# Optimization experiments

Measured on AMD Instinct MI355X. Metric: run time of the kernel, lower is better.

Reference implementation:

```python
import math
import numpy as np
import jax
import jax.numpy as jnp
from jax import lax


D_MODEL = 1024
BATCH = 8
SEQ = 4096
DEPTH = 2

PLE_DIM = 256
GRID_W = 64
BRANCH_W = 512
N_BRANCH = 4
N_IN = 10 * BRANCH_W + N_BRANCH * D_MODEL
NORM_EPS = 1e-6
LRU_BLOCKS = 8
LRU_BLOCK_DIM = BRANCH_W // LRU_BLOCKS
LRU_CONV_W = 4
LRU_C = 8.0
NA_HEADS = 8
NA_HEAD_DIM = BRANCH_W // NA_HEADS
NA_ROWS_MAX = 8
NA_COLS = 16
NA_COL_BLOCKS = GRID_W // NA_COLS
NA_BAND = 2 * NA_COLS
SSM_GROUP = 16
SSM_GROUPS = BRANCH_W // SSM_GROUP
SSM_STATE = 64
POOL_WINDOWS = (2, 4, 8, 16)
POOL_GROUP = BRANCH_W // 4


def rms_norm(x, g):
    x32 = x.astype(jnp.float32)
    y = x32 * lax.rsqrt(jnp.mean(x32 * x32, axis=-1, keepdims=True) + NORM_EPS)
    return (y * g.astype(jnp.float32)).astype(x.dtype)


def _linear_combine(left, right):
    a1, b1 = left
    a2, b2 = right
    return a1 * a2, a2 * b1 + b2


def _complex_combine(left, right):
    a1r, a1i, b1r, b1i = left
    a2r, a2i, b2r, b2i = right
    return (a1r * a2r - a1i * a2i,
            a1r * a2i + a1i * a2r,
            a2r * b1r - a2i * b1i + b2r,
            a2r * b1i + a2i * b1r + b2i)


def _rglru_direction(xc, w_r, b_r, w_i, b_i, lam, reverse):
    bsz, s, w = xc.shape
    xb = xc.reshape(bsz, s, LRU_BLOCKS, LRU_BLOCK_DIM)
    r = jax.nn.sigmoid(jnp.einsum('bsnc,ncd->bsnd', xb, w_r).reshape(bsz, s, w) + b_r)
    gi = jax.nn.sigmoid(jnp.einsum('bsnc,ncd->bsnd', xb, w_i).reshape(bsz, s, w) + b_i)
    log_a = -LRU_C * r * jax.nn.softplus(-lam)
    a = jnp.exp(log_a)
    b = jnp.sqrt(-jnp.expm1(2.0 * log_a)) * (gi * xc)
    _, h = lax.associative_scan(_linear_combine, (a, b), axis=1, reverse=reverse)
    return h


def rglru_mixer(u, conv_w, conv_b, w_r, b_r, w_i, b_i, lam):
    f32 = jnp.float32
    w = u.shape[-1]
    pad_l = LRU_CONV_W // 2
    xc = lax.conv_general_dilated(u.astype(f32), conv_w.astype(f32)[:, None, :], window_strides=(1,),
                                  padding=[(pad_l, LRU_CONV_W - 1 - pad_l)],
                                  dimension_numbers=('NWC', 'WIO', 'NWC'),
                                  feature_group_count=w) + conv_b.astype(f32)
    h_f = _rglru_direction(xc, w_r[0].astype(f32), b_r[0].astype(f32), w_i[0].astype(f32),
                           b_i[0].astype(f32), lam[0].astype(f32), False)
    h_b = _rglru_direction(xc, w_r[1].astype(f32), b_r[1].astype(f32), w_i[1].astype(f32),
                           b_i[1].astype(f32), lam[1].astype(f32), True)
    return h_f + h_b


def neighbourhood_attention(q, k, v, q_gain, k_gain, rpb):
    f32 = jnp.float32
    bsz, s, w = q.shape
    rows = s // GRID_W
    kr = min(NA_ROWS_MAX, rows)
    h, dh = NA_HEADS, NA_HEAD_DIM
    qn = rms_norm(q.reshape(bsz, s, h, dh), q_gain).astype(f32) * (dh ** -0.5)
    kn = rms_norm(k.reshape(bsz, s, h, dh), k_gain).astype(f32)
    qg = qn.reshape(bsz, rows, NA_COL_BLOCKS, NA_COLS, h, dh)
    kg = kn.reshape(bsz, rows, GRID_W, h, dh)
    vg = v.astype(f32).reshape(bsz, rows, GRID_W, h, dh)
    qcol = np.arange(GRID_W).reshape(NA_COL_BLOCKS, NA_COLS)
    band_start = np.clip(qcol[:, 0] - NA_COLS // 2, 0, GRID_W - NA_BAND)
    kcol = band_start[:, None] + np.arange(NA_BAND)
    win_start = np.clip(qcol - NA_COLS // 2, 0, GRID_W - NA_COLS)
    col_mask = ((kcol[:, None, :] >= win_start[:, :, None]) &
                (kcol[:, None, :] < win_start[:, :, None] + NA_COLS))
    dc_idx = np.clip(kcol[:, None, :] - qcol[:, :, None], -(NA_COLS - 1), NA_COLS - 1) + NA_COLS - 1
    rpb32 = rpb.astype(f32)
    mask = jnp.asarray(col_mask)[:, :, None, :]

    def one_row(r):
        rs = jnp.clip(r - kr // 2, 0, rows - kr)
        k_blk = lax.dynamic_slice_in_dim(kg, rs, kr, axis=1)[:, :, kcol]
        v_blk = lax.dynamic_slice_in_dim(vg, rs, kr, axis=1)[:, :, kcol]
        q_r = lax.dynamic_index_in_dim(qg, r, axis=1, keepdims=False)
        sc = jnp.einsum('bjqhd,brjkhd->bhjqrk', q_r, k_blk)
        dr_idx = rs + jnp.arange(kr) - r + NA_ROWS_MAX - 1
        bias = rpb32[:, dr_idx][:, :, dc_idx].transpose(0, 2, 3, 1, 4)
        sc = jnp.where(mask, sc + bias[None], -1e30)
        pr = jax.nn.softmax(sc.reshape(sc.shape[:4] + (kr * NA_BAND,)), axis=-1).reshape(sc.shape)
        return jnp.einsum('bhjqrk,brjkhd->bjqhd', pr, v_blk)

    out = lax.map(one_row, jnp.arange(rows))
    return jnp.moveaxis(out, 0, 1).reshape(bsz, s, w)


def s5_mixer(u, a_re, a_im, log_dt, b_re, b_im, c_re, c_im, d_skip, glu_w, glu_b):
    f32 = jnp.float32
    bsz, s, w = u.shape
    u32 = u.astype(f32)
    ug = u32.reshape(bsz, s, SSM_GROUPS, SSM_GROUP)
    y = u32 * d_skip.astype(f32)
    for d in range(2):
        lr = jnp.minimum(a_re[d].astype(f32), -1e-4)
        li = a_im[d].astype(f32)
        dt = jnp.exp(log_dt[d].astype(f32))[:, None]
        mag = jnp.exp(lr * dt)
        abar_r = mag * jnp.cos(li * dt)
        abar_i = mag * jnp.sin(li * dt)
        nr = abar_r - 1.0
        den = lr * lr + li * li
        fr = ((nr * lr + abar_i * li) / den)[..., None]
        fi = ((abar_i * lr - nr * li) / den)[..., None]
        br_, bi_ = b_re[d].astype(f32), b_im[d].astype(f32)
        bbar_r = fr * br_ - fi * bi_
        bbar_i = fr * bi_ + fi * br_
        bu_r = jnp.einsum('bsgc,gpc->bsgp', ug, bbar_r)
        bu_i = jnp.einsum('bsgc,gpc->bsgp', ug, bbar_i)
        a_r = jnp.broadcast_to(abar_r, (1, s, SSM_GROUPS, SSM_STATE))
        a_i = jnp.broadcast_to(abar_i, (1, s, SSM_GROUPS, SSM_STATE))
        _, _, sr, si = lax.associative_scan(_complex_combine, (a_r, a_i, bu_r, bu_i),
                                            axis=1, reverse=(d == 1))
        yd = (jnp.einsum('bsgp,gcp->bsgc', sr, c_re[d].astype(f32)) -
              jnp.einsum('bsgp,gcp->bsgc', si, c_im[d].astype(f32)))
        y = y + yd.reshape(bsz, s, w)
    yg = jax.nn.gelu(y)
    return yg * jax.nn.sigmoid(yg @ glu_w.astype(f32) + glu_b.astype(f32))


def pool_mixer(u, w_pool, scale):
    f32 = jnp.float32
    bsz, s, w = u.shape
    ug = u.astype(f32).reshape(bsz, s, len(POOL_WINDOWS), POOL_GROUP)
    cs = jnp.pad(jnp.cumsum(ug, axis=1), ((0, 0), (1, 0), (0, 0), (0, 0)))
    t = jnp.arange(s)
    outs = []
    for g, win in enumerate(POOL_WINDOWS):
        lo = jnp.clip(t - win // 2, 0, s)
        hi = jnp.clip(t - win // 2 + win, 0, s)
        cnt = (hi - lo).astype(f32)[None, :, None]
        outs.append((cs[:, hi, g] - cs[:, lo, g]) / cnt - ug[:, :, g])
    pooled = jnp.stack(outs, axis=2)
    mixed = jnp.einsum('bsgc,gcd->bsgd', pooled, w_pool.astype(f32)).reshape(bsz, s, w)
    return mixed * scale.astype(f32)


def setup_inputs(seed: int = 0) -> dict:
    key = jax.random.key(seed)
    k = jax.random.split(key, 32)
    f32 = jnp.float32
    W, G, P, C = BRANCH_W, SSM_GROUPS, SSM_STATE, SSM_GROUP

    def nrm(i, shape, scale):
        return scale * jax.random.normal(k[i], shape, f32)

    u = jax.random.uniform(k[10], (DEPTH, 2, W), f32, minval=0.9, maxval=0.999)
    a0 = u ** (1.0 / LRU_C)
    lam = jnp.log(a0) - jnp.log1p(-a0)
    a_im = jnp.pi * jnp.arange(P, dtype=f32) + nrm(15, (DEPTH, 2, G, P), 0.01)
    log_dt = jax.random.uniform(k[16], (DEPTH, 2, G), f32, minval=math.log(1e-3), maxval=math.log(1e-1))
    return {
        'x': nrm(0, (BATCH, SEQ, D_MODEL), 1.0),
        'p': nrm(1, (DEPTH, BATCH, SEQ, PLE_DIM), 1.0),
        'norm_scale': 1.0 + nrm(2, (DEPTH, D_MODEL), 0.02),
        'w_in': nrm(3, (DEPTH, D_MODEL, N_IN), D_MODEL ** -0.5),
        'lru_conv_w': nrm(4, (DEPTH, LRU_CONV_W, W), LRU_CONV_W ** -0.5),
        'lru_conv_b': nrm(5, (DEPTH, W), 0.01),
        'lru_w_r': nrm(6, (DEPTH, 2, LRU_BLOCKS, LRU_BLOCK_DIM, LRU_BLOCK_DIM), LRU_BLOCK_DIM ** -0.5),
        'lru_b_r': nrm(7, (DEPTH, 2, W), 0.01),
        'lru_w_i': nrm(8, (DEPTH, 2, LRU_BLOCKS, LRU_BLOCK_DIM, LRU_BLOCK_DIM), LRU_BLOCK_DIM ** -0.5),
        'lru_b_i': nrm(9, (DEPTH, 2, W), 0.01),
        'lru_lambda': lam,
        'na_q_gain': 1.0 + nrm(11, (DEPTH, NA_HEAD_DIM), 0.02),
        'na_k_gain': 1.0 + nrm(12, (DEPTH, NA_HEAD_DIM), 0.02),
        'na_rel_bias': nrm(13, (DEPTH, NA_HEADS, 2 * NA_ROWS_MAX - 1, 2 * NA_COLS - 1), 0.02),
        'ssm_a_re': -0.5 + nrm(14, (DEPTH, 2, G, P), 0.01),
        'ssm_a_im': a_im,
        'ssm_log_dt': log_dt,
        'ssm_b_re': nrm(17, (DEPTH, 2, G, P, C), (2 * C) ** -0.5),
        'ssm_b_im': nrm(18, (DEPTH, 2, G, P, C), (2 * C) ** -0.5),
        'ssm_c_re': nrm(19, (DEPTH, 2, G, C, P), P ** -0.5),
        'ssm_c_im': nrm(20, (DEPTH, 2, G, C, P), P ** -0.5),
        'ssm_d': nrm(21, (DEPTH, W), 1.0),
        'ssm_glu_w': nrm(22, (DEPTH, W, W), W ** -0.5),
        'ssm_glu_b': nrm(23, (DEPTH, W), 0.01),
        'pool_w': nrm(24, (DEPTH, len(POOL_WINDOWS), POOL_GROUP, POOL_GROUP), POOL_GROUP ** -0.5),
        'pool_scale': 1.0 + nrm(25, (DEPTH, W), 0.02),
        'w_branch': nrm(26, (DEPTH, N_BRANCH, W, D_MODEL), W ** -0.5),
        'w_out': nrm(27, (DEPTH, D_MODEL, D_MODEL), D_MODEL ** -0.5),
        'ple_proj': nrm(28, (DEPTH, PLE_DIM, D_MODEL), PLE_DIM ** -0.5),
        'ple_gate': nrm(29, (DEPTH, D_MODEL, D_MODEL), D_MODEL ** -0.5),
# ... rest of the reference not shown
```

## Files before the change

kernel.hip:

```cpp
#include <hip/hip_runtime.h>
#include <hip/hip_cooperative_groups.h>
#include <cstdio>
namespace cg = cooperative_groups;

typedef __attribute__((ext_vector_type(8))) short bf16x8;
typedef __attribute__((ext_vector_type(4))) float f32x4;
typedef unsigned short u16;
#define DEVI __device__ __forceinline__

constexpr int T = 32768, NZ = 4608;
constexpr int ZA_X = 0, ZA_G = 512, ZQ = 1024, ZK = 1536, ZV = 2048, ZB_G = 2560, ZC_G = 3072,
              ZD_X = 3584, ZD_G = 4096, ZMRG = 1024, ZYG = 2048;

struct Params {
  const float *x, *p, *norm_scale, *w_in, *conv_w, *conv_b, *w_r, *b_r, *w_i, *b_i, *lam, *q_gain, *k_gain, *rpb,
      *a_re, *a_im, *log_dt, *sb_re, *sb_im, *sc_re, *sc_im, *s_d, *glu_w, *glu_b, *pool_w, *pool_scale, *w_branch,
      *w_out, *ple_proj, *ple_gate;
  float* out;
  u16 *wt_in, *wt_br, *wt_out, *wt_pg, *wt_pp, *wt_glu, *wt_pool, *wt_lr, *wt_li, *hn, *z, *w1, *bg2, *ecar, *ub;
  float *ktab, *lagg, *lcar;
  unsigned* bar;
};

typedef const Params __attribute__((address_space(4)))* KP;
// ... 158 lines not shown
    if constexpr (Epi::CHAIN) keep = E.keep(cur);
    if (!keep)
#pragma unroll
    for (int a = 0; a < 2; ++a)
#pragma unroll
      for (int b = 0; b < 2; ++b)
#pragma unroll
        for (int m = 0; m < 4; ++m)
#pragma unroll
          for (int n = 0; n < 2; ++n) acc[a][b][m][n] = (f32x4){0.f, 0.f, 0.f, 0.f};
    cur = nxt; cA = nA; cB = nB; ++ui;
  }
  PG8_WAIT_V(0);
  if (wr == 0) PG8_BAR;
  PG8_BAR;
#undef PG8_SA
#undef PG8_SB
#undef PG8_STAGE
#undef PG8_LDA
#undef PG8_LDB
#undef PG8_MMA
#undef PG8_WAIT_V
#undef PG8_WAIT_L
#undef PG8_BAR
#undef PG8_SCHED
}
}
typedef f32x4 Acc8[2][2][4][2];
typedef unsigned u32x4 __attribute__((ext_vector_type(4)));
DEVI float lo16(unsigned v) { return __uint_as_float(v << 16); }
DEVI float hi16(unsigned v) { return __uint_as_float(v & 0xffff0000u); }

template <class AF, class BF>
DEVI void mma_loop(f32x4 (&acc)[4][4], int K, AF af, BF bf) {
  for (int k0 = 0; k0 < K; k0 += 32) {
    bf16x8 a[4], b[4];
#pragma unroll
    for (int i = 0; i < 4; ++i) a[i] = af(i, k0);
#pragma unroll
    for (int i = 0; i < 4; ++i) b[i] = bf(i, k0);
#pragma unroll
    for (int i = 0; i < 4; ++i)
#pragma unroll
      for (int j = 0; j < 4; ++j) acc[i][j] = mfma(a[i], b[j], acc[i][j]);
  }
}
DEVI void zero_acc(f32x4 (&acc)[4][4]) {
#pragma unroll
  for (int i = 0; i < 4; ++i)
#pragma unroll
    for (int j = 0; j < 4; ++j) acc[i][j] = f32x4{0.f, 0.f, 0.f, 0.f};
}

DEVI void tconv(const float* src, u16* dst, int nb, int K, int N, int bid, int nblk, float (*tile)[65]) {
  int tx = tidx() & 63, ty = tidx() >> 6;
  int tk = K / 64, tn = N / 64, nt = nb * tk * tn;
  for (int t = bid; t < nt; t += nblk) {
    int mb = t / (tk * tn), r = t % (tk * tn), k0 = (r / tn) * 64, n0 = (r % tn) * 64;
#pragma unroll
    for (int i = 0; i < 8; ++i) tile[ty + 8 * i][tx] = src[((size_t)mb * K + k0 + ty + 8 * i) * N + n0 + tx];
    __syncthreads();
#pragma unroll
    for (int i = 0; i < 8; ++i) dst[((size_t)mb * N + n0 + ty + 8 * i) * K + k0 + tx] = f2bf(tile[tx][ty + 8 * i]);
    __syncthreads();
  }
}

DEVI void ph_wprep(KP P, int bid, int nblk, float (*tile)[65]) {
  tconv(P->w_in, P->wt_in, 2, 1024, 9216, bid, nblk, tile);
  tconv(P->w_branch, P->wt_br, 8, 512, 1024, bid, nblk, tile);
  tconv(P->w_out, P->wt_out, 2, 1024, 1024, bid, nblk, tile);
  tconv(P->ple_gate, P->wt_pg, 2, 1024, 1024, bid, nblk, tile);
  tconv(P->ple_proj, P->wt_pp, 2, 256, 1024, bid, nblk, tile);
  tconv(P->glu_w, P->wt_glu, 2, 512, 512, bid, nblk, tile);
  tconv(P->pool_w, P->wt_pool, 8, 128, 128, bid, nblk, tile);
  tconv(P->w_r, P->wt_lr, 32, 64, 64, bid, nblk, tile);
  tconv(P->w_i, P->wt_li, 32, 64, 64, bid, nblk, tile);
}

DEVI void ph_rmsnorm(KP P, int layer, int bid, int nblk) {
  int lane = tidx() & 63, wave = tidx() >> 6;
  const float* xin = layer == 0 ? P->x : P->out;
  const float4* g4 = reinterpret_cast<const float4*>(P->norm_scale + layer * 1024);
  const int nw = nblk * 8;
  for (int t0 = bid * 8 + wave; t0 < T; t0 += nw * 4) {
    float4 v[4][4];
#pragma unroll
    for (int k = 0; k < 4; ++k) {
      const int t = t0 + k * nw;
      if (t < T) {
        const float4* x4 = reinterpret_cast<const float4*>(xin + (size_t)t * 1024);
#pragma unroll
        for (int i = 0; i < 4; ++i) v[k][i] = x4[lane + 64 * i];
      }
    }
#pragma unroll
    for (int k = 0; k < 4; ++k) {
      const int t = t0 + k * nw;
      if (t < T) {
        float ss = 0.f;
#pragma unroll
        for (int i = 0; i < 4; ++i) ss += v[k][i].x * v[k][i].x + v[k][i].y * v[k][i].y + v[k][i].z * v[k][i].z + v[k][i].w * v[k][i].w;
#pragma unroll
        for (int o = 32; o >= 1; o >>= 1) ss += __shfl_xor(ss, o);
        float rinv = rsqrtf(ss * (1.f / 1024.f) + 1e-6f);
#pragma unroll
        for (int i = 0; i < 4; ++i) {
          float4 g = g4[lane + 64 * i];
          uint2 o;
          o.x = pk2(v[k][i].x * rinv * g.x, v[k][i].y * rinv * g.y);
          o.y = pk2(v[k][i].z * rinv * g.z, v[k][i].w * rinv * g.w);
          *reinterpret_cast<uint2*>(P->hn + (size_t)t * 1024 + (lane + 64 * i) * 4) = o;
        }
      }
    }
  }
}

struct CP { float lr, li, dt, fr, fi; };
DEVI void sincos_rev(float x, float& sn, float& cs) {
  float rev = x * 0.15915494309189535f;
  rev -= rintf(rev);
  sn = __builtin_amdgcn_sinf(rev);
  cs = __builtin_amdgcn_cosf(rev);
}
DEVI CP s5p(KP P, int layer, int d, int g, int p) {
  int i1 = (layer * 2 + d) * 32 + g;
  CP c;
  c.lr = fminf(P->a_re[i1 * 64 + p], -1e-4f);
  c.li = P->a_im[i1 * 64 + p];
  c.dt = expf(P->log_dt[i1]);
  float mag = expf(c.lr * c.dt), sn = sinf(c.li * c.dt), cs = cosf(c.li * c.dt);
  float abr = mag * cs, abi = mag * sn, nr = abr - 1.f, den = c.lr * c.lr + c.li * c.li;
  c.fr = (nr * c.lr + abi * c.li) / den;
  c.fi = (abi * c.lr - nr * c.li) / den;
  return c;
}
DEVI void cpow(const CP& c, float e, float& pr, float& pi) {
  float m = expf(e * c.lr * c.dt), sn, cs;
  sincos_rev(e * c.li * c.dt, sn, cs);
  pr = m * cs;
  pi = m * sn;
}

DEVI void ph_s5pre1(KP P, int layer, int bid, int nblk, LAS unsigned char* lds) {
  int gtid = bid * NT + tidx(), gstride = nblk * NT;
  LAS float* cps = (LAS float*)lds;
  for (int idx = gtid; idx < 32 * 2 * 32 * 16; idx += gstride) {
    int co = idx & 15, tau = (idx >> 4) & 31, d = (idx >> 9) & 1, g = idx >> 10;
    int i1 = (layer * 2 + d) * 32 + g;
    __syncthreads();
    if (tidx() < 64) {
      CP c0 = s5p(P, layer, d, g, tidx());
      LAS float* o = cps + tidx() * 5;
      o[0] = c0.lr; o[1] = c0.li; o[2] = c0.dt; o[3] = c0.fr; o[4] = c0.fi;
    }
    __syncthreads();
    float acc[16];
#pragma unroll
    for (int i = 0; i < 16; ++i) acc[i] = 0.f;
    for (int p = 0; p < 64; ++p) {
      CP c;
      c.lr = cps[p * 5]; c.li = cps[p * 5 + 1]; c.dt = cps[p * 5 + 2]; c.fr = cps[p * 5 + 3]; c.fi = cps[p * 5 + 4];
      float pr, pi;
      cpow(c, (float)tau, pr, pi);
      float cr = P->sc_re[((size_t)i1 * 16 + co) * 64 + p], ci = P->sc_im[((size_t)i1 * 16 + co) * 64 + p];
      float g1r = cr * pr - ci * pi, g1i = cr * pi + ci * pr;
      float gr = g1r * c.fr - g1i * c.fi, gi = g1r * c.fi + g1i * c.fr;
      const float* br = P->sb_re + ((size_t)i1 * 64 + p) * 16;
      const float* bi = P->sb_im + ((size_t)i1 * 64 + p) * 16;
#pragma unroll
      for (int i = 0; i < 16; ++i) acc[i] += gr * br[i] - gi * bi[i];
    }
    float* o = P->ktab + (size_t)idx * 16;
#pragma unroll
    for (int i = 0; i < 16; ++i) o[i] = acc[i];
  }
  for (int idx = gtid; idx < 32 * 2 * 64 * 32; idx += gstride) {
    int i = idx & 31, p = (idx >> 5) & 63, d = (idx >> 11) & 1, g = idx >> 12;
    int i1 = (layer * 2 + d) * 32 + g;
    CP c = s5p(P, layer, d, g, p);
    float pr, pi;
    cpow(c, d == 0 ? (float)(31 - i) : (float)i, pr, pi);
    float qr = pr * c.fr - pi * c.fi, qi = pr * c.fi + pi * c.fr;
    const float* br = P->sb_re + ((size_t)i1 * 64 + p) * 16;
    const float* bi = P->sb_im + ((size_t)i1 * 64 + p) * 16;
    u16* ore = P->w1 + ((size_t)g * 256 + d * 128 + p) * 512 + i * 16;
    u16* oim = ore + (size_t)64 * 512;
#pragma unroll
    for (int ci = 0; ci < 16; ++ci) {
      ore[ci] = f2bf(qr * br[ci] - qi * bi[ci]);
      oim[ci] = f2bf(qr * bi[ci] + qi * br[ci]);
    }
  }
  for (int idx = gtid; idx < 32 * 2 * 32 * 64; idx += gstride) {
    int p = idx & 63, j = (idx >> 6) & 31, d = (idx >> 11) & 1, g = idx >> 12;
    int i1 = (layer * 2 + d) * 32 + g;
// ... 493 lines not shown
    asm volatile(
        "s_waitcnt lgkmcnt(0)\n\t"
        "ds_read_b64_tr_b16 %0, %8\n\t"
        "ds_read_b64_tr_b16 %1, %8 offset:576\n\t"
        "ds_read_b64_tr_b16 %2, %8 offset:32\n\t"
        "ds_read_b64_tr_b16 %3, %8 offset:608\n\t"
        "ds_read_b64_tr_b16 %4, %8 offset:64\n\t"
        "ds_read_b64_tr_b16 %5, %8 offset:640\n\t"
        "ds_read_b64_tr_b16 %6, %8 offset:96\n\t"
        "ds_read_b64_tr_b16 %7, %8 offset:672\n\t"
        "s_waitcnt lgkmcnt(0)"
        : "=&v"(t0), "=&v"(t1), "=&v"(t2), "=&v"(t3), "=&v"(t4), "=&v"(t5), "=&v"(t6), "=&v"(t7)
        : "v"(vr)
        : "memory");
    const bf16x8 pf = __builtin_bit_cast(bf16x8, pfu[s8]);
    oacc[0] = mfma(pf, __builtin_bit_cast(bf16x8, (u32x4_t){t0[0], t0[1], t1[0], t1[1]}), oacc[0]);
    oacc[1] = mfma(pf, __builtin_bit_cast(bf16x8, (u32x4_t){t2[0], t2[1], t3[0], t3[1]}), oacc[1]);
    oacc[2] = mfma(pf, __builtin_bit_cast(bf16x8, (u32x4_t){t4[0], t4[1], t5[0], t5[1]}), oacc[2]);
    oacc[3] = mfma(pf, __builtin_bit_cast(bf16x8, (u32x4_t){t6[0], t6[1], t7[0], t7[1]}), oacc[3]);
  }
#pragma unroll
  for (int j = 0; j < 4; ++j) {
    const float inv = __builtin_amdgcn_rcpf(__shfl(sum, q4 * 4 + j));
    const unsigned t = tb + r * 64 + jb * 16 + q4 * 4 + j;
#pragma unroll
    for (int dt = 0; dt < 4; ++dt) {
      u16* zp = P->z + (t * NZ + ZB_G + h * 64 + dt * 16 + l15);
      *zp = f2bf(oacc[dt][j] * inv * silu(bf2f(gv[j][dt])));
    }
  }
}

struct SchedS5U {
  const char* ub; const char* B; unsigned ldb2; size_t bgs;
  int nPN, nUnits, c, G;
  DEVI bool next(int i, pg8::Unit& u) const {
    const int L = i * G + c;
    if (L >= nUnits) return false;
    u.pn = L % nPN; u.pm = (L / nPN) & 3; u.g = L / (nPN * 4);
    return true;
  }
  DEVI const char* a_base(const pg8::Unit& u) const { return ub + ((size_t)u.g * 1024 + (size_t)u.pm * 256) * 1024; }
  DEVI const char* b_base(const pg8::Unit& u) const { return B + (size_t)u.g * bgs + (size_t)u.pn * 256 * ldb2; }
  DEVI unsigned a_voff(int R, int C) const { return (unsigned)R * 1024u + C * 2; }
  DEVI unsigned b_voff(int R, int C) const { return (unsigned)R * ldb2 + C * 2; }
  DEVI size_t a_kstep() const { return 128; }
  DEVI size_t b_kstep() const { return 128; }
  DEVI size_t a_hstep() const { return (size_t)128 * 1024; }
  DEVI size_t b_hstep() const { return (size_t)128 * ldb2; }
};
struct EpiE {
  static constexpr bool CHAIN = false;
  u16* O;
  DEVI void operator()(const Acc8& acc, const pg8::Unit& u, int wr, int wc, int fr, int fq) const {
    const int row0 = u.g * 1024 + u.pm * 256 + wr * 64 + fr, col0 = wc * 32 + 8 * fq;
#pragma unroll
    for (int ai = 0; ai < 2; ++ai)
#pragma unroll
      for (int m = 0; m < 4; ++m) {
        u16* rowp = O + (size_t)(row0 + ai * 128 + m * 16) * 256 + col0;
#pragma unroll
        for (int bj = 0; bj < 2; ++bj) {
          f32x4 v0 = acc[ai][bj][m][0], v1 = acc[ai][bj][m][1];
          u32x4 o = {pk2(v0[0], v0[1]), pk2(v0[2], v0[3]), pk2(v1[0], v1[1]), pk2(v1[2], v1[3])};
          *(u32x4*)(rowp + bj * 128) = o;
        }
      }
  }
};
DEVI void s5_g1(KP P, int bid, int nblk, LAS unsigned char* lds) {
  SchedS5U S{(const char*)P->ub, (const char*)P->w1, 1024u, (size_t)256 * 512 * 2, 1, 128, bid, nblk};
  EpiE E{P->ecar};
  pg8::gemm_phase<true>(lds, S, E, 512);
}

DEVI void ph_s5_carry(KP P, int layer, int bid, int nblk) {
  for (int idx = bid * NT + tidx(); idx < 8 * 32 * 2 * 64; idx += nblk * NT) {
    int p = idx & 63, d = (idx >> 6) & 1, g = (idx >> 7) & 31, b = idx >> 12;
    CP c = s5p(P, layer, d, g, p);
    float ar, ai;
    cpow(c, 32.f, ar, ai);
    float hr = 0.f, hi = 0.f;
    u16* base = P->ecar + ((size_t)g * 1024 + b * 128) * 256 + d * 128 + p;
    for (int c0 = 0; c0 < 128; c0 += 32) {
      u16 er[32], ei[32];
#pragma unroll
      for (int k = 0; k < 32; ++k) {
        const int cc = d == 0 ? c0 + k : 127 - (c0 + k);
        er[k] = base[(size_t)cc * 256];
        ei[k] = base[(size_t)cc * 256 + 64];
      }
#pragma unroll
      for (int k = 0; k < 32; ++k) {
        const int cc = d == 0 ? c0 + k : 127 - (c0 + k);
        base[(size_t)cc * 256] = f2bf(hr);
        base[(size_t)cc * 256 + 64] = f2bf(hi);
        const float nr = ar * hr - ai * hi + bf2f(er[k]), ni = ar * hi + ai * hr + bf2f(ei[k]);
        hr = nr;
        hi = ni;
      }
    }
  }
}

struct SchedS5C {
  const char* A; const char* B; int c, G;
  DEVI bool next(int i, pg8::Unit& u) const {
    const int L = i * G + c;
    if (L >= 256) return false;
    u.pn = L & 1; u.pm = (L >> 1) & 3; u.g = L >> 3;
    return true;
  }
  DEVI const char* a_base(const pg8::Unit& u) const { return A + ((size_t)u.g * 1024 + u.pm * 256) * 512; }
  DEVI const char* b_base(const pg8::Unit& u) const { return B + ((size_t)u.g * 512 + u.pn * 256) * 1536 + 1024; }
  DEVI unsigned a_voff(int R, int C) const { return (unsigned)R * 512u + C * 2; }
  DEVI unsigned b_voff(int R, int C) const { return (unsigned)R * 1536u + C * 2; }
  DEVI size_t a_kstep() const { return 128; }
  DEVI size_t b_kstep() const { return 128; }
  DEVI size_t a_hstep() const { return (size_t)128 * 512; }
  DEVI size_t b_hstep() const { return (size_t)128 * 1536; }
};
template <bool SECOND>
struct EpiYg {
  static constexpr bool CHAIN = false;
  u16* z; const u16* ub; const float* dsk;
  DEVI void operator()(const Acc8& acc, const pg8::Unit& u, int wr, int wc, int fr, int fq) const {
    const int m0 = u.pm * 256 + wr * 64 + fr, n00 = u.pn * 256 + wc * 32 + 8 * fq;
#pragma unroll
    for (int ai = 0; ai < 2; ++ai)
#pragma unroll
      for (int bj = 0; bj < 2; ++bj) {
        const int n0 = n00 + bj * 128;
        const int ch = u.g * 16 + (n0 & 15);
        f32x4 d0, d1;
        if (SECOND) { d0 = *(const f32x4*)(dsk + ch); d1 = *(const f32x4*)(dsk + ch + 4); }
#pragma unroll
        for (int mh = 0; mh < 2; ++mh) {
          u32x4 pp[2], uu[2];
          u16* yp[2];
#pragma unroll
          for (int mm = 0; mm < 2; ++mm) {
            const int m = mh * 2 + mm;
            const unsigned t = (unsigned)(m0 + ai * 128 + m * 16) * 32u + (n0 >> 4);
            yp[mm] = z + (t * NZ + ZYG + ch);
            if (SECOND) {
              pp[mm] = *(const u32x4*)yp[mm];
              uu[mm] = *(const u32x4*)(ub + (((unsigned)u.g * T + t) * 16u + (n0 & 15)));
            }
          }
#pragma unroll
          for (int mm = 0; mm < 2; ++mm) {
            const int m = mh * 2 + mm;
            f32x4 v0 = acc[ai][bj][m][0], v1 = acc[ai][bj][m][1];
            float v[8] = {v0[0], v0[1], v0[2], v0[3], v1[0], v1[1], v1[2], v1[3]};
            if (SECOND) {
              float dd[8] = {d0[0], d0[1], d0[2], d0[3], d1[0], d1[1], d1[2], d1[3]};
#pragma unroll
              for (int e = 0; e < 4; ++e) {
                v[2 * e] = gelu_t(v[2 * e] + lo16(pp[mm][e]) + dd[2 * e] * lo16(uu[mm][e]));
                v[2 * e + 1] = gelu_t(v[2 * e + 1] + hi16(pp[mm][e]) + dd[2 * e + 1] * hi16(uu[mm][e]));
              }
            }
            u32x4 o = {pk2(v[0], v[1]), pk2(v[2], v[3]), pk2(v[4], v[5]), pk2(v[6], v[7])};
            *(u32x4*)yp[mm] = o;
          }
          __builtin_amdgcn_sched_barrier(0);
        }
      }
  }
};
DEVI void s5_g2(KP P, int layer, int bid, int nblk, LAS unsigned char* lds) {
  {
    SchedS5C S{(const char*)P->ecar, (const char*)P->bg2, bid, nblk};
    EpiYg<false> E{P->z, P->ub, P->s_d + layer * 512};
    pg8::gemm_phase<true>(lds, S, E, 256);
  }
// ... 106 lines not shown
    for (int ai = 0; ai < 2; ++ai)
#pragma unroll
      for (int bj = 0; bj < 2; ++bj) {
        const int cl = cl0 + bj * 128;
        uint2 ga[4], gb[4];
#pragma unroll
        for (int m = 0; m < 4; ++m) {
          const unsigned r = row0 + ai * 128 + m * 16;
          ga[m] = *(const uint2*)(gate_row(z, ub, nb, r) + u.pn * 128 + (cl >> 1));
          gb[m] = *(const uint2*)(gate_row(z, ub, nbn, r) + u.pn * 128 + (cl >> 1));
        }
#pragma unroll
        for (int m = 0; m < 4; ++m) {
          const unsigned r = row0 + ai * 128 + m * 16;
          float f[8];
#pragma unroll
          for (int e = 0; e < 4; ++e) {
            const float a0 = (float)((ga[m].x >> (8 * e)) & 255u), a1 = (float)((ga[m].y >> (8 * e)) & 255u);
            const float b0 = (float)((gb[m].x >> (8 * e)) & 255u), b1 = (float)((gb[m].y >> (8 * e)) & 255u);
            f[e] = nb < 3 ? a0 * __builtin_amdgcn_rcpf(b0) : a0 * (1.f / 255.f);
            f[4 + e] = nb < 3 ? a1 * __builtin_amdgcn_rcpf(b1) : a1 * (1.f / 255.f);
          }
          f32x4 v0 = acc[ai][bj][m][0], v1 = acc[ai][bj][m][1];
#pragma unroll
          for (int e = 0; e < 4; ++e) { v0[e] *= f[e]; v1[e] *= f[4 + e]; }
          acc[ai][bj][m][0] = v0;
          acc[ai][bj][m][1] = v1;
          if (nb == 3) {
            u32x4 o = {pk2(v0[0], v0[1]), pk2(v0[2], v0[3]), pk2(v1[0], v1[1]), pk2(v1[2], v1[3])};
            *(u32x4*)(z + (r * NZ + ZMRG + u.pn * 256 + cl)) = o;
          }
        }
        __builtin_amdgcn_sched_barrier(0);
      }
  }
};
DEVI void ph_merge(KP P, int layer, int bid, int nblk, LAS unsigned char* lds) {
  {
    SchedNB S{(const char*)P->hn, (const char*)(P->wt_in + ((size_t)layer * 9216 + 5120) * 1024), 2048u, 2048u, (size_t)1024 * 1024 * 2, false, bid, nblk};
    EpiGateU8 E{P->z, P->ub};
    pg8::gemm_phase<true>(lds, S, E, 1024);
  }
  {
    SchedNB S{(const char*)P->z, (const char*)(P->wt_br + (size_t)layer * 4 * 1024 * 512), (unsigned)NZ * 2, 1024u, (size_t)1024 * 512 * 2, true, bid, nblk};
    EpiMergeChain E{P->z, P->ub};
    pg8::gemm_phase<true>(lds, S, E, 512);
  }
}

struct EpiWout {
  static constexpr bool CHAIN = false;
  const float* xin; float* out; u16* hn;
  DEVI void operator()(const Acc8& acc, const pg8::Unit& u, int wr, int wc, int fr, int fq) const {
    const int row0 = u.pm * 256 + wr * 64 + fr, col0 = u.pn * 256 + wc * 32 + 4 * fq;
#pragma unroll
    for (int ai = 0; ai < 2; ++ai)
#pragma unroll
      for (int m = 0; m < 4; ++m) {
        const unsigned ro = (unsigned)(row0 + ai * 128 + m * 16) * 1024u;
        f32x4 xv[2][2];
#pragma unroll
        for (int bj = 0; bj < 2; ++bj)
#pragma unroll
          for (int n = 0; n < 2; ++n) xv[bj][n] = *(const f32x4*)(xin + (ro + col0 + bj * 128 + n * 16));
#pragma unroll
        for (int bj = 0; bj < 2; ++bj)
#pragma unroll
          for (int n = 0; n < 2; ++n) {
            const unsigned o = ro + col0 + bj * 128 + n * 16;
            f32x4 v = xv[bj][n] + acc[ai][bj][m][n];
            *(f32x4*)(out + o) = v;
            uint2 h = {pk2(v[0], v[1]), pk2(v[2], v[3])};
            *(uint2*)(hn + o) = h;
          }
        if (m & 1) __builtin_amdgcn_sched_barrier(0);
      }
  }
};
DEVI void ph_wout(KP P, int layer, int bid, int nblk, LAS unsigned char* lds) {
  pg8::SchedStd S{(const char*)(P->z + ZMRG), (const char*)(P->wt_out + (size_t)layer * 1024 * 1024), (unsigned)NZ * 2, 2048u, 128, 4, bid, nblk};
  EpiWout E{layer == 0 ? P->x : P->out, P->out, P->hn};
  pg8::gemm_phase<false>(lds, S, E, 1024);
  const float* pl = P->p + (size_t)layer * T * 256;
  const int gs = nblk * NT;
  for (int idx0 = bid * NT + tidx(); idx0 < T * 32; idx0 += gs * 4) {
    f32x4 a[4], b[4];
#pragma unroll
    for (int k = 0; k < 4; ++k) {
      const int idx = idx0 + k * gs;
      if (idx < T * 32) {
        const int t = idx >> 5, c = (idx & 31) * 8;
        a[k] = *(const f32x4*)(pl + (size_t)t * 256 + c);
        b[k] = *(const f32x4*)(pl + (size_t)t * 256 + c + 4);
      }
    }
#pragma unroll
    for (int k = 0; k < 4; ++k) {
      const int idx = idx0 + k * gs;
      if (idx < T * 32) {
        const int t = idx >> 5, c = (idx & 31) * 8;
        u32x4 o = {pk2(a[k][0], a[k][1]), pk2(a[k][2], a[k][3]), pk2(b[k][0], b[k][1]), pk2(b[k][2], b[k][3])};
        *(u32x4*)(P->z + (size_t)t * NZ + c) = o;
      }
    }
  }
}

struct EpiPle {
  static constexpr bool CHAIN = false;
  const u16* z; float* out;
  DEVI void operator()(const Acc8& acc, const pg8::Unit& u, int wr, int wc, int fr, int fq) const {
    const int row0 = u.pm * 256 + wr * 64 + fr, col0 = u.pn * 256 + wc * 32 + 8 * fq;
#pragma unroll
    for (int ai = 0; ai < 2; ++ai)
#pragma unroll
      for (int bj = 0; bj < 2; ++bj) {
        const int c = col0 + bj * 128;
        u32x4 pr[4];
        f32x4 x0[4], x1[4];
#pragma unroll
        for (int m = 0; m < 4; ++m) {
          const unsigned r = row0 + ai * 128 + m * 16;
          pr[m] = *(const u32x4*)(z + (r * NZ + ZMRG + c));
          x0[m] = *(const f32x4*)(out + (r * 1024u + c));
          x1[m] = *(const f32x4*)(out + (r * 1024u + c + 4));
        }
#pragma unroll
        for (int m = 0; m < 4; ++m) {
          const unsigned r = row0 + ai * 128 + m * 16;
          f32x4 v0 = acc[ai][bj][m][0], v1 = acc[ai][bj][m][1];
          f32x4 a = x0[m], bq = x1[m];
          a[0] += sigm(v0[0]) * lo16(pr[m][0]); a[1] += sigm(v0[1]) * hi16(pr[m][0]);
          a[2] += sigm(v0[2]) * lo16(pr[m][1]); a[3] += sigm(v0[3]) * hi16(pr[m][1]);
          bq[0] += sigm(v1[0]) * lo16(pr[m][2]); bq[1] += sigm(v1[1]) * hi16(pr[m][2]);
          bq[2] += sigm(v1[2]) * lo16(pr[m][3]); bq[3] += sigm(v1[3]) * hi16(pr[m][3]);
          *(f32x4*)(out + (r * 1024u + c)) = a;
          *(f32x4*)(out + (r * 1024u + c + 4)) = bq;
        }
        __builtin_amdgcn_sched_barrier(0);
      }
  }
};
DEVI void ph_ple(KP P, int layer, int bid, int nblk, LAS unsigned char* lds) {
  {
    pg8::SchedStd S{(const char*)P->z, (const char*)(P->wt_pp + (size_t)layer * 1024 * 256), (unsigned)NZ * 2, 512u, 128, 4, bid, nblk};
    EpiZ E{P->z + ZMRG, (unsigned)NZ};
    pg8::gemm_phase<true>(lds, S, E, 256);
  }
  {
    pg8::SchedStd S{(const char*)P->hn, (const char*)(P->wt_pg + (size_t)layer * 1024 * 1024), 2048u, 2048u, 128, 4, bid, nblk};
    EpiPle E{P->z, P->out};
    pg8::gemm_phase<true>(lds, S, E, 1024);
  }
}

DEVI void ph_mix1(KP P, int layer, int bid, int nblk, LAS unsigned char* lds) {
  s5_g1(P, bid, nblk, lds);
  ph_pool(P, layer, bid, nblk, lds);
  {
    LAS float* rpl = (LAS float*)lds;
    __syncthreads();
    for (int i = tidx(); i < 8 * 465; i += NT) rpl[i] = P->rpb[layer * 8 * 465 + i] * 1.4426950408889634f;
    __syncthreads();
    int t = tidx(), lane = t & 63, wave = t >> 6;
    LAS unsigned char* vb = lds + NA_VOFF + wave * (32 * NA_RS);
    if (wave < 4) {
      for (int u = bid * 8 + wave; u < 4096; u += nblk * 8) lru_unit<false>(P, layer, u, lane);
      for (int u = bid * 8 + wave; u < 16384; u += nblk * 8) na_unit(P, layer, u, lane, rpl, vb);
    } else {
      for (int u = bid * 8 + wave; u < 16384; u += nblk * 8) na_unit(P, layer, u, lane, rpl, vb);
      for (int u = bid * 8 + wave; u < 4096; u += nblk * 8) lru_unit<false>(P, layer, u, lane);
    }
  }
}
DEVI void ph_mix2(KP P, int layer, int bid, int nblk, LAS unsigned char* lds) {
  s5_g2(P, layer, bid, nblk, lds);
  int t = tidx(), lane = t & 63, wave = t >> 6;
  for (int u = bid * 8 + wave; u < 4096; u += nblk * 8) lru_unit<true>(P, layer, u, lane);
}


#define XB_TMO      128
#define XB_XCNT(j)  (256  + 64 * (j))
#define XB_XSUB(j)  (1280 + 64 * (j))
#define XB_XGEN(j)  (2304 + 64 * (j))
#define XB_TOP      3328
#define XB_TOPGEN   3392
// ... 8 lines not shown
  const unsigned G = gridDim.x;
  unsigned sum, cnt, mine, sp = 0u;
  for (;;) {
    sum = 0u; cnt = 0u; mine = 0u;
#pragma unroll
    for (unsigned j = 0; j < 16; ++j) { const unsigned c = xb_ld(&bar[XB_XCNT(j)]); sum += c; cnt += (c > 0u) ? 1u : 0u; mine = (j == x) ? c : mine; }
    if (sum == G) break;
    __builtin_amdgcn_s_sleep(1);
    if ((++sp & 255u) == 0u) { if (xb_ld(&bar[XB_TMO])) break; if (sp > XB_SPIN_CAP) { atomicAdd(&bar[XB_TMO], 1u); break; } }
  }
  nloc = mine > 0u ? mine : 1u; nx = cnt > 0u ? cnt : 1u;
}
DEVI void xcd_barrier(unsigned* bar, volatile LAS unsigned* st) {
  asm volatile("s_waitcnt vmcnt(0)" ::: "memory");
  __syncthreads();
  if (threadIdx.x == 0) {
    const unsigned x = xb_xcc_id();
    __builtin_amdgcn_s_waitcnt(0);
    unsigned nloc = st[0], nx = st[1];
    if (nloc == 0u) { xcd_barrier_complete(bar, x, nloc, nx); st[0] = nloc; st[1] = nx; }
    const unsigned old = xb_add(&bar[XB_XSUB(x)], 1u);
    const unsigned gen = old / nloc;
    if (old + 1u == (gen + 1u) * nloc) {
      __builtin_amdgcn_fence(__ATOMIC_RELEASE, "agent");
      asm volatile("s_waitcnt vmcnt(0)" ::: "memory");
      const unsigned og = xb_add(&bar[XB_TOP], 1u);
      const unsigned tg = og / nx;
      if (og + 1u == (tg + 1u) * nx) xb_add(&bar[XB_TOPGEN], 1u);
      else XB_SPIN(xb_ld(&bar[XB_TOPGEN]) == tg, bar);
      __builtin_amdgcn_fence(__ATOMIC_ACQUIRE, "agent");
      xb_add(&bar[XB_XGEN(x)], 1u);
      asm volatile("s_waitcnt vmcnt(0)" ::: "memory");
    } else {
      XB_SPIN(xb_ld(&bar[XB_XGEN(x)]) == gen, bar);
      __builtin_amdgcn_fence(__ATOMIC_ACQUIRE, "agent");
      asm volatile("s_waitcnt vmcnt(0)" ::: "memory");
    }
  }
  __syncthreads();
}

constexpr int NPH = 18;
#ifndef PHMASK
#define PHMASK 0x1ff
#endif
template <int PH>
DEVI void run_ph(LAS unsigned char* lds, unsigned char* shm) {
  constexpr int layer = PH / 9, s = PH % 9;
  int bid = blockIdx.x, nblk = gridDim.x;
  KP P = getP();
  if constexpr (s == 0 && (PHMASK & 1)) {
    if (layer == 0) ph_wprep(P, bid, nblk, reinterpret_cast<float(*)[65]>(shm));
    ph_s5pre1(P, layer, bid, nblk, lds);
    ph_rmsnorm(P, layer, bid, nblk);
  }
  if constexpr (s == 1 && (PHMASK & 2)) {
    ph_s5pre2(P, bid, nblk);
    ph_gemm1(P, layer, bid, nblk, lds);
  }
  if constexpr (s == 2 && (PHMASK & 4)) ph_mix1(P, layer, bid, nblk, lds);
  if constexpr (s == 3 && (PHMASK & 8)) {
    ph_lru_carry(P, bid, nblk);
    ph_s5_carry(P, layer, bid, nblk);
  }
  if constexpr (s == 4 && (PHMASK & 16)) ph_mix2(P, layer, bid, nblk, lds);
  if constexpr (s == 5 && (PHMASK & 32)) ph_glu(P, layer, bid, nblk, lds);
  if constexpr (s == 6 && (PHMASK & 64)) ph_merge(P, layer, bid, nblk, lds);
  if constexpr (s == 7 && (PHMASK & 128)) ph_wout(P, layer, bid, nblk, lds);
  if constexpr (s == 8 && (PHMASK & 256)) ph_ple(P, layer, bid, nblk, lds);
}
__global__ void __launch_bounds__(512) mega(Params P_unused) {
  extern __shared__ __attribute__((aligned(16))) unsigned char shm[];
  LAS unsigned char* lds = (LAS unsigned char*)shm;
  cg::grid_group grid = cg::this_grid();
  volatile LAS unsigned* st = (volatile LAS unsigned*)(lds + pg8::STAGE_BYTES);
  if (threadIdx.x == 0) {
    st[0] = 0u; st[1] = 0u;
    KP Pq = getP();
    (void)xb_add(&Pq->bar[XB_XCNT(xb_xcc_id())], 1u);
  }
  __syncthreads();
#define RP(n) run_ph<n>(lds, shm)
#define GS() do { KP Pq = getP(); xcd_barrier(Pq->bar, st); } while (0)
  RP(0); grid.sync(); RP(1); GS(); RP(2); GS(); RP(3); GS(); RP(4); GS(); RP(5); GS();
  RP(6); GS(); RP(7); GS(); RP(8); GS();
  RP(9); GS(); RP(10); GS(); RP(11); GS(); RP(12); GS(); RP(13); GS(); RP(14); GS();
  RP(15); GS(); RP(16); GS(); RP(17);
#undef RP
#undef GS
}

extern "C" void kernel_launch(void* const* d_in, const int* in_sizes, int n_in, void* d_out, int out_size, void* d_ws,
                              size_t ws_size, hipStream_t stream) {
  Params P{};
  const float** pf = reinterpret_cast<const float**>(&P);
  for (int i = 0; i < 30; ++i) pf[i] = (const float*)d_in[i];
  P.out = (float*)d_out;
  char* w = (char*)d_ws;
  size_t off = 0;
  auto take = [&](size_t bytes) {
    char* r = w + off;
    off += (bytes + 255) & ~(size_t)255;
    return r;
  };
  P.wt_in = (u16*)take((size_t)2 * 9216 * 1024 * 2);
  P.wt_br = (u16*)take((size_t)8 * 1024 * 512 * 2);
  P.wt_out = (u16*)take((size_t)2 * 1024 * 1024 * 2);
  P.wt_pg = (u16*)take((size_t)2 * 1024 * 1024 * 2);
  P.wt_pp = (u16*)take((size_t)2 * 1024 * 256 * 2);
  P.wt_glu = (u16*)take((size_t)2 * 512 * 512 * 2);
  P.wt_pool = (u16*)take((size_t)8 * 128 * 128 * 2);
  P.wt_lr = (u16*)take((size_t)32 * 64 * 64 * 2);
  P.wt_li = (u16*)take((size_t)32 * 64 * 64 * 2);
  P.hn = (u16*)take((size_t)T * 1024 * 2);
  P.z = (u16*)take((size_t)T * NZ * 2);
  P.ub = (u16*)take((size_t)T * 512 * 2);
  P.w1 = (u16*)take((size_t)32 * 256 * 512 * 2);
  P.bg2 = (u16*)take((size_t)32 * 512 * 768 * 2);
  P.ecar = (u16*)take((size_t)32 * 1024 * 256 * 2);
  P.ktab = (float*)take((size_t)32 * 2 * 32 * 256 * 4);
  P.lagg = (float*)take((size_t)8 * 64 * 2 * 512 * 2 * 4);
  P.lcar = (float*)take((size_t)8 * 64 * 2 * 512 * 4);
  P.bar = (unsigned*)take((size_t)XCD_BAR_WORDS * 4);
  if (off > ws_size) {
    fprintf(stderr, "workspace too small: need %zu have %zu\n", off, ws_size);
    return;
  }
  static int grid_blocks = 0;
  if (!grid_blocks) {
    int dev = 0, cus = 0, per_cu = 0;
    (void)hipGetDevice(&dev);
    (void)hipDeviceGetAttribute(&cus, hipDeviceAttributeMultiprocessorCount, dev);
    (void)hipFuncSetAttribute((const void*)mega, hipFuncAttributeMaxDynamicSharedMemorySize, pg8::STAGE_BYTES + 16);
    (void)hipOccupancyMaxActiveBlocksPerMultiprocessor(&per_cu, mega, NT, pg8::STAGE_BYTES + 16);
    if (per_cu > 1) per_cu = 1;
    grid_blocks = cus * per_cu;
  }
  void* args[] = {&P};
  (void)hipMemsetAsync(P.bar, 0, (size_t)XCD_BAR_WORDS * 4, stream);
  hipError_t e = hipLaunchCooperativeKernel((void*)mega, dim3(grid_blocks), dim3(NT), args, pg8::STAGE_BYTES + 16, stream);
  if (e != hipSuccess) fprintf(stderr, "cooperative launch failed: %s (grid %d)\n", hipGetErrorString(e), grid_blocks);
}
```

Baseline: 3.422 ms.

## Simplify memory-bound loops and replace initial grid sync with XCD barrier

Removes the manual 4-way batching of loads in the RMSNorm and PLE-copy loops, going back to simple one-item-per-iteration grid-stride loops. It also halves the register-staging chunk in the S5 carry scan, from 32 to 16 entries. The first cooperative grid.sync is replaced by the custom XCD barrier, with a never-taken grid.sync kept so the cooperative-groups code stays linked. These changes trade memory-level parallelism for lower register pressure and a cheaper first barrier.

```diff
diff --git a/kernel.hip b/kernel.hip
--- a/kernel.hip
+++ b/kernel.hip
@@ -264,37 +264,25 @@
   int lane = tidx() & 63, wave = tidx() >> 6;
   const float* xin = layer == 0 ? P->x : P->out;
   const float4* g4 = reinterpret_cast<const float4*>(P->norm_scale + layer * 1024);
-  const int nw = nblk * 8;
-  for (int t0 = bid * 8 + wave; t0 < T; t0 += nw * 4) {
-    float4 v[4][4];
-#pragma unroll
-    for (int k = 0; k < 4; ++k) {
-      const int t = t0 + k * nw;
-      if (t < T) {
-        const float4* x4 = reinterpret_cast<const float4*>(xin + (size_t)t * 1024);
-#pragma unroll
-        for (int i = 0; i < 4; ++i) v[k][i] = x4[lane + 64 * i];
-      }
-    }
-#pragma unroll
-    for (int k = 0; k < 4; ++k) {
-      const int t = t0 + k * nw;
-      if (t < T) {
-        float ss = 0.f;
-#pragma unroll
-        for (int i = 0; i < 4; ++i) ss += v[k][i].x * v[k][i].x + v[k][i].y * v[k][i].y + v[k][i].z * v[k][i].z + v[k][i].w * v[k][i].w;
-#pragma unroll
-        for (int o = 32; o >= 1; o >>= 1) ss += __shfl_xor(ss, o);
-        float rinv = rsqrtf(ss * (1.f / 1024.f) + 1e-6f);
-#pragma unroll
-        for (int i = 0; i < 4; ++i) {
-          float4 g = g4[lane + 64 * i];
-          uint2 o;
-          o.x = pk2(v[k][i].x * rinv * g.x, v[k][i].y * rinv * g.y);
-          o.y = pk2(v[k][i].z * rinv * g.z, v[k][i].w * rinv * g.w);
-          *reinterpret_cast<uint2*>(P->hn + (size_t)t * 1024 + (lane + 64 * i) * 4) = o;
-        }
-      }
+  for (int t = bid * 8 + wave; t < T; t += nblk * 8) {
+    const float4* x4 = reinterpret_cast<const float4*>(xin + (size_t)t * 1024);
+    float4 v[4];
+    float ss = 0.f;
+#pragma unroll
+    for (int i = 0; i < 4; ++i) {
+      v[i] = x4[lane + 64 * i];
+      ss += v[i].x * v[i].x + v[i].y * v[i].y + v[i].z * v[i].z + v[i].w * v[i].w;
+    }
+#pragma unroll
+    for (int o = 32; o >= 1; o >>= 1) ss += __shfl_xor(ss, o);
+    float rinv = rsqrtf(ss * (1.f / 1024.f) + 1e-6f);
+#pragma unroll
+    for (int i = 0; i < 4; ++i) {
+      float4 g = g4[lane + 64 * i];
+      uint2 o;
+      o.x = pk2(v[i].x * rinv * g.x, v[i].y * rinv * g.y);
+      o.y = pk2(v[i].z * rinv * g.z, v[i].w * rinv * g.w);
+      *reinterpret_cast<uint2*>(P->hn + (size_t)t * 1024 + (lane + 64 * i) * 4) = o;
     }
   }
 }
@@ -954,16 +942,16 @@
     cpow(c, 32.f, ar, ai);
     float hr = 0.f, hi = 0.f;
     u16* base = P->ecar + ((size_t)g * 1024 + b * 128) * 256 + d * 128 + p;
-    for (int c0 = 0; c0 < 128; c0 += 32) {
-      u16 er[32], ei[32];
-#pragma unroll
-      for (int k = 0; k < 32; ++k) {
+    for (int c0 = 0; c0 < 128; c0 += 16) {
+      u16 er[16], ei[16];
+#pragma unroll
+      for (int k = 0; k < 16; ++k) {
         const int cc = d == 0 ? c0 + k : 127 - (c0 + k);
         er[k] = base[(size_t)cc * 256];
         ei[k] = base[(size_t)cc * 256 + 64];
       }
 #pragma unroll
-      for (int k = 0; k < 32; ++k) {
+      for (int k = 0; k < 16; ++k) {
         const int cc = d == 0 ? c0 + k : 127 - (c0 + k);
         base[(size_t)cc * 256] = f2bf(hr);
         base[(size_t)cc * 256 + 64] = f2bf(hi);
@@ -1236,27 +1224,11 @@
   EpiWout E{layer == 0 ? P->x : P->out, P->out, P->hn};
   pg8::gemm_phase<false>(lds, S, E, 1024);
   const float* pl = P->p + (size_t)layer * T * 256;
-  const int gs = nblk * NT;
-  for (int idx0 = bid * NT + tidx(); idx0 < T * 32; idx0 += gs * 4) {
-    f32x4 a[4], b[4];
-#pragma unroll
-    for (int k = 0; k < 4; ++k) {
-      const int idx = idx0 + k * gs;
-      if (idx < T * 32) {
-        const int t = idx >> 5, c = (idx & 31) * 8;
-        a[k] = *(const f32x4*)(pl + (size_t)t * 256 + c);
-        b[k] = *(const f32x4*)(pl + (size_t)t * 256 + c + 4);
-      }
-    }
-#pragma unroll
-    for (int k = 0; k < 4; ++k) {
-      const int idx = idx0 + k * gs;
-      if (idx < T * 32) {
-        const int t = idx >> 5, c = (idx & 31) * 8;
-        u32x4 o = {pk2(a[k][0], a[k][1]), pk2(a[k][2], a[k][3]), pk2(b[k][0], b[k][1]), pk2(b[k][2], b[k][3])};
-        *(u32x4*)(P->z + (size_t)t * NZ + c) = o;
-      }
-    }
+  for (int idx = bid * NT + tidx(); idx < T * 32; idx += nblk * NT) {
+    int t = idx >> 5, c = (idx & 31) * 8;
+    f32x4 a = *(const f32x4*)(pl + (size_t)t * 256 + c), b = *(const f32x4*)(pl + (size_t)t * 256 + c + 4);
+    u32x4 o = {pk2(a[0], a[1]), pk2(a[2], a[3]), pk2(b[0], b[1]), pk2(b[2], b[3])};
+    *(u32x4*)(P->z + (size_t)t * NZ + c) = o;
   }
 }
 
@@ -1431,7 +1403,8 @@
   __syncthreads();
 #define RP(n) run_ph<n>(lds, shm)
 #define GS() do { KP Pq = getP(); xcd_barrier(Pq->bar, st); } while (0)
-  RP(0); grid.sync(); RP(1); GS(); RP(2); GS(); RP(3); GS(); RP(4); GS(); RP(5); GS();
+  if (gridDim.x == 0x7fffffffu) grid.sync();
+  RP(0); GS(); RP(1); GS(); RP(2); GS(); RP(3); GS(); RP(4); GS(); RP(5); GS();
   RP(6); GS(); RP(7); GS(); RP(8); GS();
   RP(9); GS(); RP(10); GS(); RP(11); GS(); RP(12); GS(); RP(13); GS(); RP(14); GS();
   RP(15); GS(); RP(16); GS(); RP(17);
```

Measured after the change: 3.388 ms. Within noise of the previous version (-1.0%).
